# Optimization experiments

Hardware: AMD Instinct MI355X
Metric: run time of the kernel (lower is better)

Reference implementation:

```python
"""One layer of a hybrid decoder trunk: parallel DSA-style sparse attention and RWKV-7 time-mixing branches with a Griffin-style gated merge, then a SwiGLU FFN, a Gemma-3n-style per-layer embedding, and a final RMSNorm.

Inputs:
  x         (BATCH, SEQ, D_MODEL) float32  residual stream
  p         (DEPTH, BATCH, SEQ, D_PLE) float32  per-layer input embeddings
  positions (BATCH, SEQ) int32  rotary positions
  plus all learned parameters, each stacked with a leading DEPTH axis.
Output: (BATCH, SEQ, D_MODEL).
"""
import jax, jax.numpy as jnp
from jax import lax

D_MODEL = 4096
BATCH = 2
SEQ = 8192
DEPTH = 1

N_HEADS_A = 16
HEAD_DIM_A = 128
N_KV_A = 4
D_A = N_HEADS_A * HEAD_DIM_A
KV_DIM = N_KV_A * HEAD_DIM_A
N_HEADS_IDX = 16
HEAD_DIM_IDX = 128
D_IDX_Q = N_HEADS_IDX * HEAD_DIM_IDX
TOPK_MAX = 256
Q_BLOCK = 128
ROPE_THETA = 10000.0
HEAD_DIM_B = 64
D_B = 2048
N_HEADS_B = D_B // HEAD_DIM_B
LORA_DECAY = 96
LORA_A = 96
LORA_GATE = 256
GN_EPS = 64e-5
IN_SIZES = (D_A, KV_DIM, KV_DIM, D_IDX_Q, HEAD_DIM_IDX, N_HEADS_IDX, D_B, D_B, D_B)
D_IN = D_A + 2 * KV_DIM + D_IDX_Q + HEAD_DIM_IDX + N_HEADS_IDX + 3 * D_B
D_FF = ((8 * D_MODEL // 3 + 255) // 256) * 256
D_PLE = 256
RMS_EPS = 1e-6


def _rms(x):
    x32 = x.astype(jnp.float32)
    return (x32 * lax.rsqrt(jnp.mean(x32 * x32, axis=-1, keepdims=True) + RMS_EPS)).astype(x.dtype)


def rmsnorm(x, g):
    return _rms(x) * g


def rope(t, positions):
    d = t.shape[-1]
    inv_freq = ROPE_THETA ** (-jnp.arange(0, d, 2, dtype=jnp.float32) / d)
    ang = positions.astype(jnp.float32)[..., None] * inv_freq
    cos = jnp.cos(ang)[:, :, None, :].astype(t.dtype)
    sin = jnp.sin(ang)[:, :, None, :].astype(t.dtype)
    t1, t2 = t[..., : d // 2], t[..., d // 2:]
    return jnp.concatenate([t1 * cos - t2 * sin, t1 * sin + t2 * cos], axis=-1)


def token_shift(t):
    return jnp.pad(t, ((0, 0), (1, 0), (0, 0)))[:, :-1]


def split_in(proj):
    outs, start = [], 0
    for size in IN_SIZES:
        outs.append(proj[..., start:start + size])
        start += size
    return outs


def dsa_attention(q, k, v, q_idx, k_idx, w_idx):
    """q: (B,S,H,hd); k,v: (B,S,G,hd); q_idx: (B,S,HI,dI); k_idx: (B,S,dI); w_idx: (B,S,HI).
    Indexer I[t,s] = sum_h w[t,h] relu(q_idx[t,h].k_idx[s]); each query keeps top-k causal keys,
    gathers them and runs softmax attention over the gathered set only. Returns (B,S,D_A)."""
    B, S = q.shape[0], q.shape[1]
    topk = min(TOPK_MAX, S // 4)
    nb = S // Q_BLOCK
    key_pos = jnp.arange(S)

    def to_blocks(t):
        return jnp.moveaxis(t.reshape((B, nb, Q_BLOCK) + t.shape[2:]), 1, 0)

    def one_block(args):
        blk, q_blk, qi_blk, wi_blk = args
        q_pos = blk * Q_BLOCK + jnp.arange(Q_BLOCK)
        causal = key_pos[None, :] <= q_pos[:, None]
        logits = jnp.einsum('bqhd,bsd->bqhs', qi_blk, k_idx) * (HEAD_DIM_IDX ** -0.5)
        score = jnp.einsum('bqh,bqhs->bqs', wi_blk, jax.nn.relu(logits)).astype(jnp.float32)
        score = jnp.where(causal[None], score, -jnp.inf)
        _, idx = lax.top_k(score, topk)
        k_sel = jax.vmap(lambda kk, ii: kk[ii])(k, idx)
        v_sel = jax.vmap(lambda vv, ii: vv[ii])(v, idx)
        qg = q_blk.reshape(B, Q_BLOCK, N_KV_A, N_HEADS_A // N_KV_A, HEAD_DIM_A)
        s = jnp.einsum('bqgnd,bqkgd->bqgnk', qg, k_sel).astype(jnp.float32) * (HEAD_DIM_A ** -0.5)
        valid = idx <= q_pos[None, :, None]
        s = jnp.where(valid[:, :, None, None, :], s, -jnp.inf)
        prob = jax.nn.softmax(s, axis=-1).astype(v.dtype)
        o = jnp.einsum('bqgnk,bqkgd->bqgnd', prob, v_sel)
        return o.reshape(B, Q_BLOCK, D_A)

    out = lax.map(one_block, (jnp.arange(nb), to_blocks(q), to_blocks(q_idx), to_blocks(w_idx)))
    return jnp.moveaxis(out, 0, 1).reshape(B, S, D_A)


def rwkv7_time_mix(xn, r, k, v, mu_rkv, mu_wag, w0, w1, w2, a0, a1, a2, g1, g2,
                   k_k, k_a, r_k, ln_w, ln_b):
    """RWKV-7 time mixing. xn: (B,S,D); r,k,v: (B,S,D_B) from the combined projection. Returns (B,S,D_B)."""
    B, S, _ = xn.shape
    dt = xn.dtype
    r = r + (token_shift(r) - r) * mu_rkv[0]
    k = k + (token_shift(k) - k) * mu_rkv[1]
    v = v + (token_shift(v) - v) * mu_rkv[2]
    xx = token_shift(xn) - xn
    xw = xn + xx * mu_wag[0]
    xa = xn + xx * mu_wag[1]
    xg = xn + xx * mu_wag[2]
    w = -jax.nn.softplus(-(w0 + jnp.tanh(xw @ w1) @ w2)) - 0.5
    decay = jnp.exp(-jnp.exp(w.astype(jnp.float32)))
    a = jax.nn.sigmoid(a0 + (xa @ a1) @ a2)
    g = jax.nn.sigmoid(xg @ g1) @ g2
    kk = (k * k_k).astype(jnp.float32).reshape(B, S, N_HEADS_B, HEAD_DIM_B)
    kk = kk / jnp.maximum(jnp.linalg.norm(kk, axis=-1, keepdims=True), 1e-12)
    k = k * (1.0 + (a - 1.0) * k_a)

    def heads(t):
        return jnp.moveaxis(t.astype(jnp.float32).reshape(B, S, N_HEADS_B, HEAD_DIM_B), 1, 0)

    a_h = a.astype(jnp.float32).reshape(B, S, N_HEADS_B, HEAD_DIM_B)
    xs = (heads(r), heads(decay), heads(k), heads(v),
          jnp.moveaxis(-kk, 1, 0), jnp.moveaxis(kk * a_h, 1, 0))

    def step(state, inp):
        r_t, w_t, k_t, v_t, a_t, b_t = inp
        sa = jnp.einsum('bhij,bhj->bhi', state, a_t)
        state = (state * w_t[:, :, None, :] + sa[..., None] * b_t[:, :, None, :]
                 + v_t[..., None] * k_t[:, :, None, :])
        return state, jnp.einsum('bhij,bhj->bhi', state, r_t)

    state0 = jnp.zeros((B, N_HEADS_B, HEAD_DIM_B, HEAD_DIM_B), jnp.float32)
    _, y = lax.scan(step, state0, xs)
    y = jnp.moveaxis(y, 0, 1)
    mu = jnp.mean(y, axis=-1, keepdims=True)
    var = jnp.mean(jnp.square(y - mu), axis=-1, keepdims=True)
    y = ((y - mu) * lax.rsqrt(var + GN_EPS)).reshape(B, S, D_B).astype(dt) * ln_w + ln_b
    rh = r.reshape(B, S, N_HEADS_B, HEAD_DIM_B)
    kh = k.reshape(B, S, N_HEADS_B, HEAD_DIM_B)
    vh = v.reshape(B, S, N_HEADS_B, HEAD_DIM_B)
    bonus = jnp.sum(rh * kh * r_k, axis=-1, keepdims=True) * vh
    return (y + bonus.reshape(B, S, D_B)) * g


def setup_inputs(seed: int = 0) -> dict:
    key = jax.random.key(seed)
    ks = jax.random.split(key, 40)
    L, D = DEPTH, D_MODEL

    def nrm(k, shape, scale):
        return jax.random.normal(k, shape, jnp.float32) * scale

    def uni(k, shape):
        return jax.random.uniform(k, shape, jnp.float32)

    return {
        "x": nrm(ks[0], (BATCH, SEQ, D), 1.0),
        "p": nrm(ks[1], (L, BATCH, SEQ, D_PLE), 1.0),
        "positions": jnp.broadcast_to(jnp.arange(SEQ, dtype=jnp.int32), (BATCH, SEQ)),
        "norm_mix": 1.0 + nrm(ks[2], (L, D), 0.02),
        "w_in": nrm(ks[3], (L, D, D_IN), D ** -0.5),
        "mu_rkv": uni(ks[4], (L, 3, D_B)),
        "mu_wag": uni(ks[5], (L, 3, D)),
        "w0": nrm(ks[6], (L, D_B), 0.5),
        "w1": nrm(ks[7], (L, D, LORA_DECAY), D ** -0.5),
        "w2": nrm(ks[8], (L, LORA_DECAY, D_B), 0.1 * LORA_DECAY ** -0.5),
        "a0": nrm(ks[9], (L, D_B), 0.1),
        "a1": nrm(ks[10], (L, D, LORA_A), D ** -0.5),
        "a2": nrm(ks[11], (L, LORA_A, D_B), 0.1 * LORA_A ** -0.5),
        "g1": nrm(ks[12], (L, D, LORA_GATE), D ** -0.5),
        "g2": nrm(ks[13], (L, LORA_GATE, D_B), LORA_GATE ** -0.5),
        "k_k": 0.85 + nrm(ks[14], (L, D_B), 0.02),
        "k_a": 1.0 + nrm(ks[15], (L, D_B), 0.02),
        "r_k": nrm(ks[16], (L, N_HEADS_B, HEAD_DIM_B), 0.05),
        "ln_w": 1.0 + nrm(ks[17], (L, D_B), 0.02),
        "ln_b": nrm(ks[18], (L, D_B), 0.02),
        "w_pa": nrm(ks[19], (L, D_A, D), D_A ** -0.5),
        "w_pb": nrm(ks[20], (L, D_B, D), D_B ** -0.5),
        "w_gate": nrm(ks[21], (L, D, 2 * D), D ** -0.5),
        "b_gate": nrm(ks[22], (L, 2 * D), 0.02),
        "w_o": nrm(ks[23], (L, D, D), D ** -0.5),
        "norm_ffn": 1.0 + nrm(ks[24], (L, D), 0.02),
        "w_ffn1": nrm(ks[25], (L, D, D_FF), D ** -0.5),
        "w_ffn3": nrm(ks[26], (L, D, D_FF), D ** -0.5),
        "w_ffn2": nrm(ks[27], (L, D_FF, D), D_FF ** -0.5),
        "w_ple_gate": nrm(ks[28], (L, D, D), D ** -0.5),
        "w_ple": nrm(ks[29], (L, D_PLE, D), D_PLE ** -0.5),
        "norm_final": 1.0 + nrm(ks[30], (D,), 0.02),
    }


def reference(x, p, positions, norm_mix, w_in, mu_rkv, mu_wag, w0, w1, w2, a0, a1, a2,
              g1, g2, k_k, k_a, r_k, ln_w, ln_b, w_pa, w_pb, w_gate, b_gate, w_o,
              norm_ffn, w_ffn1, w_ffn3, w_ffn2, w_ple_gate, w_ple, norm_final):
    B, S, _ = x.shape
    h = x
    for i in range(DEPTH):
        xn = rmsnorm(h, norm_mix[i])
        q, k, v, qi, ki, wi, rb, kb, vb = split_in(xn @ w_in[i])
        q = rope(q.reshape(B, S, N_HEADS_A, HEAD_DIM_A), positions)
        k = rope(k.reshape(B, S, N_KV_A, HEAD_DIM_A), positions)
        v = v.reshape(B, S, N_KV_A, HEAD_DIM_A)
        qi = rope(qi.reshape(B, S, N_HEADS_IDX, HEAD_DIM_IDX), positions)
        ki = rope(ki[:, :, None, :], positions)[:, :, 0, :]
        wi = wi * (N_HEADS_IDX ** -0.5)
        y_a = dsa_attention(q, k, v, qi, ki, wi) @ w_pa[i]
        y_b = rwkv7_time_mix(xn, rb, kb, vb, mu_rkv[i], mu_wag[i], w0[i], w1[i], w2[i],
                             a0[i], a1[i], a2[i], g1[i], g2[i], k_k[i], k_a[i], r_k[i],
                             ln_w[i], ln_b[i]) @ w_pb[i]
        gates = jax.nn.sigmoid(xn @ w_gate[i] + b_gate[i])
        g_a, g_b = gates[..., :D_MODEL], gates[..., D_MODEL:]
        h = h + (g_a * y_a + g_b * y_b) @ w_o[i]
        xf = rmsnorm(h, norm_ffn[i])
        h = h + (jax.nn.silu(xf @ w_ffn1[i]) * (xf @ w_ffn3[i])) @ w_ffn2[i]
        h = h + jax.nn.sigmoid(_rms(h) @ w_ple_gate[i]) * (p[i] @ w_ple[i])
    return rmsnorm(h, norm_final)
```

## Files before the change

kernel.hip:

```cpp
#include <hip/hip_runtime.h>
#include <cstdio>
#include <cstdint>
__device__ __forceinline__ int lane_opaque() { int l; asm volatile("v_mbcnt_lo_u32_b32 %0, -1, 0\n\tv_mbcnt_hi_u32_b32 %0, -1, %0" : "=v"(l)); return l; }

namespace pg8 {
#define PG8_LAS __attribute__((address_space(3)))
typedef unsigned short bf16_t;
typedef short bf16x8 __attribute__((ext_vector_type(8)));
typedef float f32x4 __attribute__((ext_vector_type(4)));
typedef unsigned u32x4 __attribute__((ext_vector_type(4)));
constexpr int BM = 256, BK = 64, HALF = 128, HTB = HALF * BK * 2  , STAGE_BYTES = 8 * HTB, NXCD = 8, WGM = 8;

__host__ __device__ __forceinline__ int lds_byte(int r, int c) { const int st = (r >> 4) * 2 + (c >> 5), rr = r & 15, cc = c & 31, ob = rr * 64 + cc * 2; return st * 1024 + (ob ^ (((ob >> 9) & 1) << 5)); }
__host__ __device__ __forceinline__ void stage_rc(int b, int& R, int& C) { const int st = b / 1024, sb = b % 1024, swz = sb ^ (((sb >> 9) & 1) << 5); R = (st >> 1) * 16 + swz / 64; C = (st & 1) * 32 + (swz % 64) / 2; }
__host__ __device__ __forceinline__ int perm32(int rho) { const int n = rho >> 4, i = rho & 15; return 8 * (i >> 2) + 4 * n + (i & 3); }

struct Unit { int pm, pn; };
struct Gemm { const bf16_t* A; const bf16_t* Bt; int M, N, K; };

struct StaticOrder {
    int nM, nN, nwg, G, c;
    __host__ __device__ void init(int M, int N, int G_, int c_) { nM = M / BM; nN = N / BM; nwg = nM * nN; G = G_; c = c_; }
    __host__ __device__ bool next(int i, Unit& u) const {
        const long L = (long)i * G + c; if (L >= nwg) return false;
// ... 427 lines not shown
    float* h; const bf16* pp; const float* ss_in; float* ss_out;
    DI bool keep(const Unit&) const { return false; }
    DI void operator()(f4 (&acc)[2][2][4][2], const Unit& u, int wr, int wc, int fr, int fq) const {
        { const int ln_ = lane_opaque(); fr = ln_ & 15; fq = ln_ >> 4; }
        const int row0 = u.pm * BM + wr * 64 + fr, col0 = u.pn * BM + wc * 32 + 8 * fq;
#pragma unroll
        for (int ai = 0; ai < 2; ++ai)
#pragma unroll
            for (int m = 0; m < 4; ++m) { const int row = row0 + ai * HALF + m * 16; const float r = __builtin_amdgcn_rsqf(ss_in[row] * (1.0f / D) + RMS_EPS); float s = 0.f;
#pragma unroll
                for (int bj = 0; bj < 2; ++bj) { const size_t off = (size_t)row * D + col0 + bj * HALF;
                    f4 p0, p1; unpack8(*(const v4u*)(pp + off), p0, p1);
                    f4 h0 = *(const f4*)(h + off), h1 = *(const f4*)(h + off + 4);
#pragma unroll
                    for (int e = 0; e < 4; ++e) { h0[e] += sigmoidf_(acc[ai][bj][m][0][e] * r) * p0[e]; h1[e] += sigmoidf_(acc[ai][bj][m][1][e] * r) * p1[e]; }
                    *(f4*)(h + off) = h0; *(f4*)(h + off + 4) = h1;
                    s += (h0[0] * h0[0] + h0[1] * h0[1]) + (h0[2] * h0[2] + h0[3] * h0[3]) + (h1[0] * h1[0] + h1[1] * h1[1]) + (h1[2] * h1[2] + h1[3] * h1[3]); }
                s += __shfl_xor(s, 16); s += __shfl_xor(s, 32);
                if (fq == 0) atomicAdd(ss_out + row, s); }
    }
};

struct Stack3Order {
    int G, c;
    DI bool next(int i, Unit& u) const { const int L = i * G + c; if (L >= 1536) return false; const int which = L >> 9, r = L & 511; u.pm = which * 64 + (r & 63); u.pn = which * 8 + (r >> 6); return true; }
    DI void a_ready(const Unit&) const {}
    DI void done(const Unit&) const {}
};
struct ChainOrder {
    pg8::StaticOrder so;
    DI bool next(int i, Unit& u) const { Unit t; if (!so.next(i >> 1, t)) return false; const int which = i & 1; u.pm = which * 64 + t.pm; u.pn = which * 16 + t.pn; return true; }
    DI void a_ready(const Unit&) const {}
    DI void done(const Unit&) const {}
};
}

constexpr size_t MiB = 1u << 20;
constexpr size_t WS_CTL = 0, CTL_ZERO_BYTES = 1 * MiB;
constexpr int CW_TMO = 0, CW_BAR = 4096;
constexpr size_t SS1_OFF = 256 * 1024, SS2_OFF = 320 * 1024, SS3_OFF = 384 * 1024;
constexpr size_t WS_RSTDX = 1 * MiB;
constexpr size_t WS_BONUS = 2 * MiB;
constexpr size_t WS_RCOS = 4 * MiB, WS_RSIN = 8 * MiB;
constexpr size_t WS_WI = 12 * MiB;
constexpr size_t WS_PB = 13 * MiB;
constexpr size_t WS_WPAB = 24 * MiB;
constexpr size_t WS_WO = 56 * MiB, WS_WPG = 88 * MiB;
constexpr size_t WS_WPLE = 120 * MiB;
constexpr size_t WS_WL2 = 122 * MiB;
constexpr size_t WS_R1 = 126 * MiB;
constexpr size_t WS_WCAT = 126 * MiB;
constexpr size_t WS_XB = 288 * MiB;
constexpr size_t WS_SCORE = 126 * MiB;
constexpr size_t WS_IDX = 382 * MiB;
constexpr size_t WS_DECAY = 126 * MiB;
constexpr size_t WS_AOUT = 254 * MiB;
constexpr size_t WS_ALORA = 318 * MiB;
constexpr size_t WS_W13 = 126 * MiB;
constexpr size_t WS_W2 = 298 * MiB;
constexpr size_t WS_Q = 416 * MiB, WS_K = 480 * MiB, WS_V = 496 * MiB, WS_QI = 512 * MiB, WS_KI = 576 * MiB;
constexpr size_t WS_RB = 580 * MiB, WS_KB = 644 * MiB, WS_VB = 708 * MiB, WS_LORA = 772 * MiB, WS_GATES = 804 * MiB;
constexpr size_t WS_Y = 416 * MiB;
constexpr size_t WS_MIX = 416 * MiB;
constexpr size_t WS_H1B = 544 * MiB;
constexpr size_t WS_U = 672 * MiB;
constexpr size_t WS_H2B = 416 * MiB;
constexpr size_t WS_PP = 544 * MiB;
constexpr size_t WS_AO = 1060 * MiB;
constexpr size_t WS_GOUT = 1188 * MiB;
constexpr size_t WS_END = 1252 * MiB;

constexpr int RING_OFF = 0, RING_BYTES = 131072;
constexpr int LDSCTL_OFF = RING_BYTES, MISC_OFF = LDSCTL_OFF + 320;
constexpr int LDS_BYTES = 147456;
constexpr int NWAVES = 8;

struct Args {
    const float* in[32]; float* out; unsigned char* ws; int ph_lo, ph_hi;
};
enum { I_X = 0, I_P, I_POS, I_NORM_MIX, I_W_IN, I_MU_RKV, I_MU_WAG, I_W0, I_W1, I_W2, I_A0, I_A1, I_A2, I_G1, I_G2, I_KK, I_KA, I_RK, I_LNW, I_LNB,
       I_WPA, I_WPB, I_WGATE, I_BGATE, I_WO, I_NORM_FFN, I_WFFN1, I_WFFN3, I_WFFN2, I_WPLEG, I_WPLE, I_NORM_FINAL };

struct TrSrc { const float* p; int ld, col0, nvalid, kvalid; const float* ksc; const float* mu; int mumode; };
DI void tr_item(const TrSrc& s, bf16* WT, int dK, int n0, int k0, LAS unsigned* T, int lane) {
    const int ng = lane & 15, kq = lane >> 4;
    f32x4 v[8][2]; f32x2 sc[8];
    const bool nok = 4 * ng < s.nvalid;
#pragma unroll
    for (int st = 0; st < 8; ++st) { const int k = k0 + 8 * st + 2 * kq;
#pragma unroll
        for (int j = 0; j < 2; ++j) v[st][j] = (nok && k + j < s.kvalid) ? *(const f32x4*)(s.p + (size_t)(k + j) * s.ld + s.col0 + 4 * ng) : (f32x4){0.f, 0.f, 0.f, 0.f};
        f32x2 c = {1.f, 1.f};
        if (s.ksc) c = *(const f32x2*)(s.ksc + k);
        if (s.mumode == 1) { const f32x2 m = *(const f32x2*)(s.mu + k); c = c * (1.0f - m); } else if (s.mumode == 2) { const f32x2 m = *(const f32x2*)(s.mu + k); c = c * m; }
        sc[st] = c; }
#pragma unroll
    for (int st = 0; st < 8; ++st) { const int kp = 4 * st + kq;
#pragma unroll
        for (int i = 0; i < 4; ++i) T[(4 * ng + i) * 32 + (kp ^ (4 * (ng & 7)))] = pk2(v[st][0][i] * sc[st][0], v[st][1][i] * sc[st][1]); }
    LDS_WAIT(); asm volatile("" ::: "memory");
#pragma unroll
    for (int j = 0; j < 8; ++j) { const int n = (lane >> 3) + 8 * j, c = lane & 7;
        *(GAS v4u*)(WT + (size_t)(n0 + n) * dK + k0 + 8 * c) = *(const LAS v4u*)(T + n * 32 + 4 * (c ^ ((n >> 2) & 7))); }
    LDS_WAIT(); asm volatile("" ::: "memory");
}
DI TrSrc src_wcat(const float* const* in, int n0) {
    TrSrc s; s.p = in[I_W_IN]; s.ld = DIN; s.col0 = 0; s.nvalid = 64; s.kvalid = D; s.ksc = in[I_NORM_MIX]; s.mu = nullptr; s.mumode = 0;
    const int tile = n0 >> 8, p = n0 & 255, bj = p >> 7, hh = (p >> 6) & 1;
    if (tile < 8)        s.col0 = 0    + (2 * tile + hh) * 128 + 64 * bj;
    else if (tile < 10)  s.col0 = 2048 + (2 * (tile - 8) + hh) * 128 + 64 * bj;
    else if (tile < 12)  s.col0 = 2560 + (tile - 10) * 256 + p;
    else if (tile < 20)  s.col0 = 3072 + (2 * (tile - 12) + hh) * 128 + 64 * bj;
    else if (tile == 20) { if (hh == 0) s.col0 = 5120 + 64 * bj; else if (bj == 0) { s.col0 = 5248; s.nvalid = 16; } else s.nvalid = 0; }
    else if (tile < 45)  s.col0 = 5264 + (tile - 21) * 256 + p;
    else if (tile < 49)  { const int c = (tile - 45) * 256 + p;
        const int seg = c < 128 ? 0 : c < 256 ? 1 : c < 512 ? 2 : c < 640 ? 3 : c < 768 ? 4 : 5, sbeg = seg == 0 ? 0 : seg == 1 ? 128 : seg == 2 ? 256 : seg == 3 ? 512 : seg == 4 ? 640 : 768;
        const int kind = seg % 3;
        s.p = in[kind == 0 ? I_W1 : (kind == 1 ? I_A1 : I_G1)]; s.ld = kind == 2 ? 256 : 96; s.col0 = c - sbeg; s.mu = in[I_MU_WAG] + kind * D; s.mumode = seg < 3 ? 1 : 2;
        if (kind != 2) s.nvalid = (s.col0 == 0) ? 64 : 32; }
    else { s.p = in[I_WGATE]; s.ld = 2 * D; s.col0 = (tile - 49) * 256 + p; }
    return s;
}
DI TrSrc src_plain(const float* p, int ld, int col0, int kvalid, const float* ksc) { TrSrc s; s.p = p; s.ld = ld; s.col0 = col0; s.nvalid = 64; s.kvalid = kvalid; s.ksc = ksc; s.mu = nullptr; s.mumode = 0; return s; }

DI void convert_set_a(const float* const* in, unsigned char* ws, LAS unsigned* scr, int gw, int NGW, int lane) {
    constexpr int I0 = (NCAT / 64) * (D / 64);
    constexpr int I1 = (D / 64) * (DA / 64);
    constexpr int I3 = (D / 64) * (D / 64);
    constexpr int I5 = (D / 64) * (DPLE / 64);
    constexpr int I6 = (DB / 64) * (256 / 64);
    constexpr int NITEMS = I0 + 2 * I1 + 2 * I3 + I5 + 3 * I6;
    for (int it = gw; it < NITEMS; it += NGW) {
        int r = it;
        if (r < I0) { const int nblk = NCAT / 64, kb = r / nblk, nb = r % nblk; tr_item(src_wcat(in, 64 * nb), (bf16*)(ws + WS_WCAT), D, 64 * nb, 64 * kb, scr, lane); continue; } r -= I0;
        if (r < 2 * I1) { const int w = r / I1; r -= w * I1; const int nblk = D / 64, kb = r / nblk, nb = r % nblk;
            tr_item(src_plain(in[w ? I_WPB : I_WPA], D, 64 * nb, DA, nullptr), (bf16*)(ws + WS_WPAB) + (size_t)w * D * DA, DA, 64 * nb, 64 * kb, scr, lane); continue; } r -= 2 * I1;
        if (r < 2 * I3) { const int w = r / I3; r -= w * I3; const int nblk = D / 64, kb = r / nblk, nb = r % nblk;
            tr_item(src_plain(in[w ? I_WPLEG : I_WO], D, 64 * nb, D, nullptr), (bf16*)(ws + (w ? WS_WPG : WS_WO)), D, 64 * nb, 64 * kb, scr, lane); continue; } r -= 2 * I3;
        if (r < I5) { const int nblk = D / 64, kb = r / nblk, nb = r % nblk; tr_item(src_plain(in[I_WPLE], D, 64 * nb, DPLE, nullptr), (bf16*)(ws + WS_WPLE), DPLE, 64 * nb, 64 * kb, scr, lane); continue; } r -= I5;
        { const int w = r / I6; r -= w * I6; const int nblk = DB / 64, kb = r / nblk, nb = r % nblk;
          tr_item(src_plain(in[w == 0 ? I_W2 : (w == 1 ? I_A2 : I_G2)], DB, 64 * nb, w == 2 ? 256 : 96, nullptr), (bf16*)(ws + WS_WL2) + (size_t)w * DB * 256, 256, 64 * nb, 64 * kb, scr, lane); }
    }
}
DI void convert_set_b(const float* const* in, unsigned char* ws, LAS unsigned* scr, int gw, int NGW, int lane) {
    constexpr int I0 = (N13 / 64) * (D / 64), I1 = (D / 64) * (DFF / 64);
    for (int it = gw; it < I0 + I1; it += NGW) {
        int r = it;
        if (r < I0) { const int nblk = N13 / 64, kb = r / nblk, nb = r % nblk, n0 = 64 * nb, tile = n0 >> 8, p = n0 & 255;
            tr_item(src_plain(in[(p >> 7) ? I_WFFN3 : I_WFFN1], DFF, tile * 128 + (p & 127), D, in[I_NORM_FFN]), (bf16*)(ws + WS_W13), D, n0, 64 * kb, scr, lane); continue; } r -= I0;
        { const int nblk = D / 64, kb = r / nblk, nb = r % nblk; tr_item(src_plain(in[I_WFFN2], D, 64 * nb, DFF, nullptr), (bf16*)(ws + WS_W2), DFF, 64 * nb, 64 * kb, scr, lane); }
    }
}
DI void prologue_rows(const float* const* in, unsigned char* ws, int gw, int NGW, int lane) {
    const float* x = in[I_X]; bf16* xb = (bf16*)(ws + WS_XB); float* rstd = (float*)(ws + WS_RSTDX);
    for (int m = gw; m < M; m += NGW) {
        const GAS f32x4* xr = (const GAS f32x4*)(x + (size_t)m * D) + lane; GAS v2u* o = (GAS v2u*)(xb + (size_t)m * D) + lane; float s = 0.f;
f32x4 xv[16];
#pragma unroll
        for (int j = 0; j < 16; ++j) xv[j] = xr[64 * j];
#pragma unroll
        for (int j = 0; j < 16; ++j) { const f32x4 v = xv[j]; s += (v.x * v.x + v.y * v.y) + (v.z * v.z + v.w * v.w); v2u w; w.x = pk2(v.x, v.y); w.y = pk2(v.z, v.w); o[64 * j] = w; }
        s = wave_sum(s);
        if (lane == 0) rstd[m] = 1.0f / sqrtf(s * (1.0f / D) + RMS_EPS);
    }
    const int* pos = (const int*)in[I_POS]; float* rc = (float*)(ws + WS_RCOS); float* rsn = (float*)(ws + WS_RSIN);
    for (int e = gw * 64 + lane; e < M * 64; e += NGW * 64) {
        const int m = e >> 6, i = e & 63; double inv = 1.0; for (int j = 0; j < i; ++j) inv *= 0.8659643233600653523;
        const double ang = (double)pos[m] * inv;
        const double qd = __builtin_rint(ang * 0.63661977236758134308); const int qi = (int)((long long)qd & 3);
        double r = __builtin_fma(-qd, 1.5707963267948965580, ang); r = __builtin_fma(-qd, 6.1232339957367658860e-17, r);
        const double r2 = r * r;
        const double sn = r * (1.0 + r2 * (-1.0 / 6 + r2 * (1.0 / 120 + r2 * (-1.0 / 5040 + r2 * (1.0 / 362880 + r2 * (-1.0 / 39916800 + r2 * (1.0 / 6227020800.0)))))));
        const double cs = 1.0 + r2 * (-0.5 + r2 * (1.0 / 24 + r2 * (-1.0 / 720 + r2 * (1.0 / 40320 + r2 * (-1.0 / 3628800 + r2 * (1.0 / 479001600.0 + r2 * (-1.0 / 87178291200.0)))))));
        const double c4 = (qi == 0) ? cs : (qi == 1) ? -sn : (qi == 2) ? -cs : sn;
        const double s4 = (qi == 0) ? sn : (qi == 1) ? cs : (qi == 2) ? -sn : -cs;
        rc[e] = (float)c4; rsn[e] = (float)s4;
    }
    const float* p = in[I_P]; bf16* pb = (bf16*)(ws + WS_PB);
    for (int e = gw * 64 + lane; e < M * DPLE / 4; e += NGW * 64) { const f32x4 v = ((const GAS f32x4*)p)[e]; v2u w; w.x = pk2(v.x, v.y); w.y = pk2(v.z, v.w); ((GAS v2u*)pb)[e] = w; }
}
DI void build_alora(unsigned char* ws, int gtid, int NT) {
    const bf16* L = (const bf16*)(ws + WS_LORA); bf16* A = (bf16*)(ws + WS_ALORA);
    for (int e = gtid; e < 3 * M * 32; e += NT) {
        const int which = e / (M * 32), r = e - which * (M * 32), m = r >> 5, j0 = (r & 31) * 8;
        f32x4 o0 = {0.f, 0.f, 0.f, 0.f}, o1 = o0;
        const int width = which == 2 ? 256 : 96, ca = which == 0 ? 0 : (which == 1 ? 128 : 256), cbb = which == 0 ? 512 : (which == 1 ? 640 : 768);
        if (j0 < width) {
            f32x4 c0, c1, p0 = {0.f, 0.f, 0.f, 0.f}, p1 = p0;
            epi::unpack8(*(const v4u*)(L + (size_t)m * LORA_LD + ca + j0), c0, c1);
            if ((m & (SEQ - 1)) != 0) epi::unpack8(*(const v4u*)(L + (size_t)(m - 1) * LORA_LD + cbb + j0), p0, p1);
            o0 = c0 + p0; o1 = c1 + p1;
            if (which == 0) {
#pragma unroll
                for (int t = 0; t < 4; ++t) { o0[t] = 1.0f - 2.0f / (__expf(2.0f * o0[t]) + 1.0f); o1[t] = 1.0f - 2.0f / (__expf(2.0f * o1[t]) + 1.0f); } }
            if (which == 2) {
#pragma unroll
                for (int t = 0; t < 4; ++t) { o0[t] = sigmoidf_(o0[t]); o1[t] = sigmoidf_(o1[t]); } }
        }
        *(v4u*)(A + ((size_t)which * M + m) * 256 + j0) = epi::pack8(o0, o1);
    }
}

constexpr int IDX_TS = 272;
constexpr int IDX_TILE_BYTES = 64 * IDX_TS;
// ... 89 lines not shown
#pragma unroll
            for (int o = 1; o < 64; o <<= 1) { const int v = __shfl_down(S, o); if (lane + o < 64) S += v; }
            const int E = S - T;
            const bool found = (E < kk) && (kk <= S);
            int d = 0, knew = 0;
            if (found) { int run = E;
                if (run + c3 >= kk) { d = 4 * lane + 3; knew = kk - run; } else { run += c3;
                if (run + c2 >= kk) { d = 4 * lane + 2; knew = kk - run; } else { run += c2;
                if (run + c1 >= kk) { d = 4 * lane + 1; knew = kk - run; } else { run += c1; d = 4 * lane; knew = kk - run; } } } }
            const unsigned long long fm = __ballot(found); const int src = fm ? (int)__builtin_ctzll(fm) : 0;
            d = __shfl(d, src); knew = __shfl(knew, src);
            prefix |= ((unsigned)d) << shift; pmask |= 0xffu << shift; kk = knew;
            asm volatile("" ::: "memory");
        }
        int pos = 0, eqt = 0;
#pragma unroll
        for (int j = 0; j < 32; ++j) if (64 * j < n4) {
            bool eq[4], gt[4]; unsigned long long em[4]; int eq_before = eqt;
#pragma unroll
            for (int c = 0; c < 4; ++c) { const unsigned u = key[j][c]; eq[c] = (u == prefix); gt[c] = (u > prefix); em[c] = __ballot(eq[c]); eq_before += __builtin_popcountll(em[c] & lt_mask); }
            bool take[4]; unsigned long long tm[4]; int tk_before = pos, run_eq = eq_before;
#pragma unroll
            for (int c = 0; c < 4; ++c) { take[c] = gt[c] || (eq[c] && run_eq < kk); run_eq += eq[c] ? 1 : 0; tm[c] = __ballot(take[c]); tk_before += __builtin_popcountll(tm[c] & lt_mask); }
            int slot = tk_before;
#pragma unroll
            for (int c = 0; c < 4; ++c) { if (take[c]) { if (slot < TOPK) out[slot] = 256 * j + 4 * lane + c; ++slot; } }
#pragma unroll
            for (int c = 0; c < 4; ++c) { pos += __builtin_popcountll(tm[c]); eqt += __builtin_popcountll(em[c]); }
        }
    }
}

DI void indexer_phase(unsigned char* ws, LAS unsigned char* lds, int wave) {
    float* scratch = (float*)(ws + WS_SCORE) + (size_t)blockIdx.x * 32 * SEQ;
    for (int pr = blockIdx.x; pr < 256; pr += gridDim.x) {
        const int b = pr >> 7, j = pr & 127;
        for (int half = 0; half < 2; ++half) { const int blk = half ? 255 - j : j;
            indexer_unit(ws, lds, b, blk, scratch, wave);
            VM_WAIT(); __syncthreads();
#ifndef REP_SEL
#define REP_SEL 1
#endif
            for (int rs_ = 0; rs_ < REP_SEL; ++rs_) select_unit(ws, lds, b, blk, scratch, wave);
            VM_WAIT(); __syncthreads(); }
    }
}

typedef int v4i __attribute__((ext_vector_type(4)));
#define ATT_FENCE() asm volatile("" ::: "memory")
DI void attn_worker(unsigned char* ws, LAS unsigned char* lds, LAS unsigned* qctr, int wave) {
    const int lane = lane_opaque();
    const bf16* q = (const bf16*)(ws + WS_Q); const bf16* kbuf = (const bf16*)(ws + WS_K); const bf16* vbuf = (const bf16*)(ws + WS_V);
    const int* idx = (const int*)(ws + WS_IDX); bf16* ao = (bf16*)(ws + WS_AO);
    LAS int* idl = (LAS int*)(lds + wave * 5120); LAS float* pl = (LAS float*)(lds + wave * 5120 + 1024);
    const int G = gridDim.x, bg = blockIdx.x & 7, b = bg >> 2, g = bg & 3;
    const int nbk = (G - bg + 7) >> 3, rank = blockIdx.x >> 3, nq = (SEQ - rank + nbk - 1) / nbk;
    const int kr = lane & 15, kq = lane >> 4;
    const int kg = lane >> 4, dg = lane & 15;
    const bf16* kbase = kbuf + (size_t)(b * SEQ) * KVD + g * 128 + 8 * kq;
    const bf16* vbase = vbuf + (size_t)(b * SEQ) * KVD + g * 128 + 8 * dg;
    int qn; { unsigned v_ = 0u; if (lane == 0) v_ = __hip_atomic_fetch_add(qctr, 1u, __ATOMIC_RELAXED, __HIP_MEMORY_SCOPE_WORKGROUP); qn = __builtin_amdgcn_readfirstlane((int)v_); }
    int ixg[4]; bf16x8 qf[4];
    if (qn < nq) { const int mq = b * SEQ + rank + nbk * qn;
#pragma unroll
        for (int c = 0; c < 4; ++c) ixg[c] = idx[(size_t)mq * TOPK + lane + 64 * c];
#pragma unroll
        for (int ks = 0; ks < 4; ++ks) { if (kr < 4) qf[ks] = *(const bf16x8*)(q + (size_t)mq * DA + (4 * g + kr) * 128 + 32 * ks + 8 * kq); else qf[ks] = (bf16x8){0, 0, 0, 0, 0, 0, 0, 0}; } }
    while (qn < nq) {
        const int t = rank + nbk * qn, mq = b * SEQ + t, nvalid = (t + 1 < TOPK) ? t + 1 : TOPK;
#pragma unroll
        for (int c = 0; c < 4; ++c) idl[lane + 64 * c] = ixg[c];
        LDS_WAIT(); ATT_FENCE();
        int qn2; { unsigned v_ = 0u; if (lane == 0) v_ = __hip_atomic_fetch_add(qctr, 1u, __ATOMIC_RELAXED, __HIP_MEMORY_SCOPE_WORKGROUP); qn2 = __builtin_amdgcn_readfirstlane((int)v_); }
        if (qn2 < nq) { const int mq2 = b * SEQ + rank + nbk * qn2;
#pragma unroll
            for (int c = 0; c < 4; ++c) ixg[c] = idx[(size_t)mq2 * TOPK + lane + 64 * c]; }
        ATT_FENCE();
        int kidx[16];
#pragma unroll
        for (int kt = 0; kt < 16; ++kt) kidx[kt] = idl[64 * (kr >> 2) + 4 * kt + (kr & 3)];
        f32x4 s[16]; bf16x8 kf[3][2][4];
#pragma unroll
        for (int hg = 0; hg < 2; ++hg) {
#pragma unroll
            for (int j = 0; j < 2; ++j) { const bf16* kp = kbase + (size_t)kidx[2 * hg + j] * KVD;
#pragma unroll
                for (int ks = 0; ks < 4; ++ks) kf[hg][j][ks] = *(const bf16x8*)(kp + 32 * ks); }
            ATT_FENCE(); }
#pragma unroll
        for (int hg = 0; hg < 8; ++hg) {
            if (hg + 2 < 8) {
#pragma unroll
                for (int j = 0; j < 2; ++j) { const bf16* kp = kbase + (size_t)kidx[2 * (hg + 2) + j] * KVD;
#pragma unroll
                    for (int ks = 0; ks < 4; ++ks) kf[(hg + 2) % 3][j][ks] = *(const bf16x8*)(kp + 32 * ks); }
                ATT_FENCE(); }
#pragma unroll
            for (int j = 0; j < 2; ++j) { f32x4 a = {0.f, 0.f, 0.f, 0.f};
#pragma unroll
                for (int ks = 0; ks < 4; ++ks) a = __builtin_amdgcn_mfma_f32_16x16x32_bf16(kf[hg % 3][j][ks], qf[ks], a, 0, 0, 0);
                s[2 * hg + j] = a; }
        }
        if (qn2 < nq && kr < 4) { const int mq2 = b * SEQ + rank + nbk * qn2;
#pragma unroll
            for (int ks = 0; ks < 4; ++ks) qf[ks] = *(const bf16x8*)(q + (size_t)mq2 * DA + (4 * g + kr) * 128 + 32 * ks + 8 * kq); }
        ATT_FENCE();
        v4i ix[3][2]; v4u vv[3][8];
// ... 110 lines not shown
    unsigned spins = 0;
    while ((unsigned)__builtin_amdgcn_readfirstlane(__hip_atomic_load(p, __ATOMIC_RELAXED, __HIP_MEMORY_SCOPE_WORKGROUP)) < v) { __builtin_amdgcn_s_sleep(1); if (++spins > (1u << 24)) break; }
    asm volatile("" ::: "memory");
}
constexpr int SC_YW_OFF = 2 * SC_BUF_BYTES;
constexpr int SC_NSCAN = 2, SC_NLOAD = 2;

DI void scan_task(const float* const* in, unsigned char* ws, float* y, LAS unsigned char* lds, LAS unsigned* ctr, int task, int wave) {
    const int lane = lane_opaque();
    float* bonus = (float*)(ws + WS_BONUS);
    constexpr int NCHUNK = SEQ / SC_STEPS;
    const int bh = task >> 2, qr = task & 3, b = bh >> 5, h = bh & 31;
    if (wave < SC_NSCAN) {
        const int rl = lane >> 3, cg = lane & 7, vrow = 8 * wave + rl;
        f32x4 s0 = {0.f, 0.f, 0.f, 0.f}, s1 = s0;
        LAS float* yb = (LAS float*)(lds + SC_YW_OFF + wave * 1024);
        for (int c = 0; c < NCHUNK; ++c) {
            lds_wait_ge(ctr, (unsigned)(c + 1)); lds_wait_ge(ctr + 1, (unsigned)(c + 1));
            const LAS unsigned char* buf = lds + (c & 1) * SC_BUF_BYTES;
            ScanVec A, B; scan_ld(A, (const LAS float*)buf, cg, vrow);
#pragma unroll 2
            for (int s = 0; s < SC_STEPS; s += 2) {
                scan_ld(B, (const LAS float*)(buf + (s + 1) * SC_STEP_BYTES), cg, vrow);
                const float y0 = scan_step(s0, s1, A);
                if (s + 2 < SC_STEPS) scan_ld(A, (const LAS float*)(buf + (s + 2) * SC_STEP_BYTES), cg, vrow);
                const float y1 = scan_step(s0, s1, B);
                if (cg == 0) { yb[s * 8 + rl] = y0; yb[(s + 1) * 8 + rl] = y1; }
            }
            lds_signal(ctr + 2 + wave, lane);
            { const int s = lane >> 1, hf = lane & 1, t = c * SC_STEPS + s;
              *(f32x4*)(y + (size_t)(b * SEQ + t) * DB + h * HDB + 16 * qr + 8 * wave + 4 * hf) = *(const LAS f32x4*)(yb + s * 8 + 4 * hf); }
            asm volatile("s_waitcnt lgkmcnt(0)" ::: "memory");
        }
    } else if (wave < SC_NSCAN + SC_NLOAD) {
        const int lw = wave - SC_NSCAN, rl = lane >> 4, cg = lane & 15, col0 = h * HDB + 4 * cg;
        ScanConst C; C.mu_r = *(const f32x4*)(in[I_MU_RKV] + col0); C.mu_k = *(const f32x4*)(in[I_MU_RKV] + DB + col0); C.mu_v = *(const f32x4*)(in[I_MU_RKV] + 2 * DB + col0);
        C.kkw = *(const f32x4*)(in[I_KK] + col0); C.kaw = *(const f32x4*)(in[I_KA] + col0); C.rkw = *(const f32x4*)(in[I_RK] + col0);
        ScanRaw R[4];
#pragma unroll
        for (int p = 0; p < 4; ++p) scan_issue(R[p], ws, b, h, 4 * (lw + 2 * p) + rl, cg);
        for (int c = 0; c < NCHUNK; ++c) {
            if (c >= 2) { lds_wait_ge(ctr + 2, (unsigned)(c - 1)); lds_wait_ge(ctr + 3, (unsigned)(c - 1)); }
            LAS float* base = (LAS float*)(lds + (c & 1) * SC_BUF_BYTES); const int t0 = c * SC_STEPS;
#pragma unroll
            for (int p = 0; p < 4; ++p) { const int st = 4 * (lw + 2 * p) + rl;
                scan_emit(R[p], C, base + st * (SC_STEP_BYTES / 4), cg, qr, qr == 0 ? bonus + (size_t)(b * SEQ + t0 + st) * NHB + h : nullptr);
                if (c + 1 < NCHUNK) scan_issue(R[p], ws, b, h, t0 + SC_STEPS + st, cg); }
            lds_signal(ctr + lw, lane);
        }
    }
}

constexpr int ATT_LDS_OFF = 90112;
DI void scan_attn_phase(const float* const* in, unsigned char* ws, float* y, LAS unsigned char* lds, LAS unsigned* ctr, int wave, int lane) {
    bool first = true;
    for (int task = blockIdx.x; task < BATCH * NHB * 4 || first; task += gridDim.x) {
        __syncthreads();
        if (wave == 0 && lane_opaque() == 0) { ((LAS v4u*)ctr)[0] = (v4u){0u, 0u, 0u, 0u}; ((LAS v4u*)ctr)[1] = (v4u){0u, 0u, 0u, 0u}; }
        __syncthreads();
        if (task < BATCH * NHB * 4) scan_task(in, ws, y, lds, ctr, task, wave);
        if (first) attn_worker(ws, lds + ATT_LDS_OFF, ctr + 4, wave);
        first = false;
    }
}

DI void gn_phase(const float* const* in, unsigned char* ws, const float* y, int gw, int NGW, int lane) {
    const bf16* vb = (const bf16*)(ws + WS_VB); const bf16* gout = (const bf16*)(ws + WS_GOUT);
    const float* bonus = (const float*)(ws + WS_BONUS); bf16* ro = (bf16*)(ws + WS_AO) + (size_t)M * DB;
    const int per = (M * 8 + NGW - 1) / NGW, it0 = gw * per, it1 = (it0 + per < M * 8) ? it0 + per : M * 8;
    const int hh = lane >> 4, cg = lane & 15;
#pragma unroll 2
    for (int it = it0; it < it1; ++it) {
        const int m = it >> 3, h = (it & 7) * 4 + hh, col = h * HDB + 4 * cg; const size_t o = (size_t)m * DB + col;
        const f32x4 yv = *(const f32x4*)(y + o);
        const f32x4 vc = bf4(*(const v2u*)(vb + o)), g4 = bf4(*(const v2u*)(gout + o));
        f32x4 vp = {0.f, 0.f, 0.f, 0.f}; if (m & (SEQ - 1)) vp = bf4(*(const v2u*)(vb + o - DB));
        const float bc = bonus[(size_t)m * NHB + h];
        const f32x4 lw = *(const f32x4*)(in[I_LNW] + col), lb = *(const f32x4*)(in[I_LNB] + col), muv = *(const f32x4*)(in[I_MU_RKV] + 2 * DB + col);
        const float mean = red16((yv[0] + yv[1]) + (yv[2] + yv[3])) * (1.0f / 64.0f); const f32x4 d = yv - mean;
        const float var = red16((d[0] * d[0] + d[1] * d[1]) + (d[2] * d[2] + d[3] * d[3])) * (1.0f / 64.0f);
        const f32x4 yn = d * (1.0f / sqrtf(var + GN_EPS)) * lw + lb;
        const f32x4 v1 = vc + (vp - vc) * muv;
        const f32x4 res = (yn + v1 * bc) * g4;
        v2u w; w.x = pk2(res[0], res[1]); w.y = pk2(res[2], res[3]);
        *(v2u*)(ro + o) = w;
    }
}

DI void final_phase(const float* const* in, unsigned char* ws, float* out, int gw, int NGW, int lane) {
    const float* ss3 = (const float*)(ws + SS3_OFF); const float* nf = in[I_NORM_FINAL];
    for (int m = gw; m < M; m += NGW) { const float r = 1.0f / sqrtf(ss3[m] * (1.0f / D) + RMS_EPS);
        GAS f32x4* o = (GAS f32x4*)(out + (size_t)m * D) + lane; const GAS f32x4* g = (const GAS f32x4*)nf + lane;
#pragma unroll 4
        for (int j = 0; j < 16; ++j) { f32x4 v = o[64 * j]; const f32x4 gg = g[64 * j]; v = v * r * gg; o[64 * j] = v; } }
}

#ifndef MK_N_LAUNCHES
#define MK_N_LAUNCHES 1
#endif
constexpr int N_PHASES = 13;
#ifndef REP_P2
#define REP_P2 1
#endif
#ifndef REP_P3
#define REP_P3 1
#endif
#ifndef REP_P6
#define REP_P6 1
#endif
#ifndef REP_P7
#define REP_P7 1
#endif
#ifndef REP_P10
#define REP_P10 1
#endif
#ifndef REP_C
#define REP_C 1
#endif
#ifndef PG8_SP2
#define PG8_SP2 true
#endif
#ifndef PG8_ALIGN
#define PG8_ALIGN true
#endif

__global__ void __launch_bounds__(NWAVES * 64, 2) hybrid_fwd(Args args) {
    extern __shared__ __attribute__((aligned(16))) unsigned char lds_raw[];
    LAS unsigned char* lds = (LAS unsigned char*)lds_raw;
    volatile LAS unsigned* MISC = (volatile LAS unsigned*)(lds + MISC_OFF);
    const int wave = __builtin_amdgcn_readfirstlane(threadIdx.x >> 6);
    const int G = gridDim.x, gw = blockIdx.x * NWAVES + wave, NGW = G * NWAVES;
    unsigned char* ws = args.ws; const float* const* in = args.in;
    { const int tid0 = wave * 64 + lane_opaque(); for (int u = tid0; u < (LDS_BYTES - LDSCTL_OFF) / 4; u += NWAVES * 64) ((LAS unsigned*)(lds + LDSCTL_OFF))[u] = 0u; }
    __syncthreads();
    unsigned* ctl = (unsigned*)(ws + WS_CTL);
    XcdBarrier bar; bar.bar = ctl + CW_BAR; bar.x = 0; bar.st = nullptr;
    const bool multi = (args.ph_hi - args.ph_lo) > 1;
    if (multi) bar = xcd_barrier_post(ctl + CW_BAR, MISC + 8, wave == 0 && lane_opaque() == 0);
    const int lo = args.ph_lo, hi = args.ph_hi;
#ifndef PHASE_MASK
#define PHASE_MASK 0x3fff
#endif
#define IN(k) ((((PHASE_MASK) >> (k)) & 1) && lo <= (k) && (k) < hi)
#define SEAM(k) do { if (IN(k) && IN((k) + 1)) xcd_barrier(bar, wave == 0 && lane_opaque() == 0); } while (0)
#define LANE lane_opaque()
    LAS unsigned* scr = (LAS unsigned*)(lds + RING_OFF + wave * 16384);

    if (IN(0)) { const int lane = LANE; for (int rep = 0; rep < REP_C; ++rep) { convert_set_a(in, ws, scr, gw, NGW, lane); prologue_rows(in, ws, gw, NGW, lane); } }
    SEAM(0);
    if (IN(1)) {
        pg8::Gemm g{(const bf16*)(ws + WS_XB), (const bf16*)(ws + WS_WCAT), M, NCAT, D}; pg8::StaticOrder S; S.init(M, NCAT, G, (int)blockIdx.x);
        epi::InProj E{(bf16*)(ws + WS_Q), (bf16*)(ws + WS_K), (bf16*)(ws + WS_V), (bf16*)(ws + WS_QI), (bf16*)(ws + WS_KI), (bf16*)(ws + WS_RB), (bf16*)(ws + WS_KB), (bf16*)(ws + WS_VB),
                      (bf16*)(ws + WS_LORA), (bf16*)(ws + WS_GATES), (float*)(ws + WS_WI), (const float*)(ws + WS_RSTDX), (const float*)(ws + WS_RCOS), (const float*)(ws + WS_RSIN)};
        pg8::gemm_phase<epi::InProj, pg8::StaticOrder, PG8_ALIGN, PG8_SP2>(lds + RING_OFF, g, S, E, wave);
    }
    SEAM(1);
    if (IN(2)) { for (int rep = 0; rep < REP_P2; ++rep) indexer_phase(ws, lds + RING_OFF, wave); }
    SEAM(2);
    if (IN(4)) build_alora(ws, blockIdx.x * (NWAVES * 64) + wave * 64 + LANE, G * NWAVES * 64);
    SEAM(4);
    if (IN(5)) {
        int k256 = 256; asm volatile("" : "+s"(k256));
        pg8::Gemm g{(const bf16*)(ws + WS_ALORA), (const bf16*)(ws + WS_WL2), 3 * M, 3 * DB, k256}; epi::Stack3Order S{G, (int)blockIdx.x};
        epi::LoraUp E{(float*)(ws + WS_DECAY), (bf16*)(ws + WS_AOUT), (bf16*)(ws + WS_GOUT), in[I_W0], in[I_A0]};
        pg8::gemm_phase<epi::LoraUp, epi::Stack3Order, PG8_ALIGN, PG8_SP2>(lds + RING_OFF, g, S, E, wave);
    }
    SEAM(5);
    if (IN(6)) { for (int rep = 0; rep < REP_P6; ++rep) scan_attn_phase(in, ws, args.out, lds + RING_OFF, (LAS unsigned*)(lds + MISC_OFF + 64), wave, LANE); }
    SEAM(6);
    if (IN(7)) { for (int rep = 0; rep < REP_P7; ++rep) gn_phase(in, ws, args.out, gw, NGW, LANE); }
    if (IN(7)) { const int lane = LANE; __syncthreads(); for (int rep = 0; rep < REP_C; ++rep) convert_set_b(in, ws, scr, gw, NGW, lane); }
    SEAM(7);
    if (IN(8)) {
        pg8::Gemm g{(const bf16*)(ws + WS_AO), (const bf16*)(ws + WS_WPAB), 2 * M, 2 * D, DA}; epi::ChainOrder S; S.so.init(M, D, G, (int)blockIdx.x);
        epi::GateMix E{(const bf16*)(ws + WS_GATES), in[I_BGATE], (bf16*)(ws + WS_MIX)};
        pg8::gemm_phase<epi::GateMix, epi::ChainOrder, PG8_ALIGN, PG8_SP2>(lds + RING_OFF, g, S, E, wave);
    }
    SEAM(8);
    if (IN(9)) {
        pg8::Gemm g{(const bf16*)(ws + WS_MIX), (const bf16*)(ws + WS_WO), M, D, D}; pg8::StaticOrder S; S.init(M, D, G, (int)blockIdx.x);
        epi::Resid E{in[I_X], args.out, (bf16*)(ws + WS_H1B), (float*)(ws + SS1_OFF)};
        pg8::gemm_phase<epi::Resid, pg8::StaticOrder, PG8_ALIGN, PG8_SP2>(lds + RING_OFF, g, S, E, wave);
    }
    SEAM(9);
    if (IN(10)) {
        pg8::Gemm g{(const bf16*)(ws + WS_H1B), (const bf16*)(ws + WS_W13), M, N13, D}; pg8::StaticOrder S; S.init(M, N13, G, (int)blockIdx.x);
        epi::FfnUp E{(const float*)(ws + SS1_OFF), (bf16*)(ws + WS_U)};
        pg8::gemm_phase<epi::FfnUp, pg8::StaticOrder, PG8_ALIGN, PG8_SP2>(lds + RING_OFF, g, S, E, wave);
#if REP_P10 > 1
        pg8::gemm_phase<epi::FfnUp, pg8::StaticOrder, PG8_ALIGN, PG8_SP2>(lds + RING_OFF, g, S, E, wave);
#endif
    }
    SEAM(10);
    if (IN(11)) {
        { pg8::Gemm g{(const bf16*)(ws + WS_U), (const bf16*)(ws + WS_W2), M, D, DFF}; pg8::StaticOrder S; S.init(M, D, G, (int)blockIdx.x);
          epi::Resid E{args.out, args.out, (bf16*)(ws + WS_H2B), (float*)(ws + SS2_OFF)};
          pg8::gemm_phase<epi::Resid, pg8::StaticOrder, PG8_ALIGN, PG8_SP2>(lds + RING_OFF, g, S, E, wave); }
        { int k256 = 256; asm volatile("" : "+s"(k256));
          pg8::Gemm g{(const bf16*)(ws + WS_PB), (const bf16*)(ws + WS_WPLE), M, D, k256}; pg8::StaticOrder S; S.init(M, D, G, (int)blockIdx.x);
          epi::StoreBf E{(bf16*)(ws + WS_PP), D};
          pg8::gemm_phase<epi::StoreBf, pg8::StaticOrder, PG8_ALIGN, PG8_SP2>(lds + RING_OFF, g, S, E, wave); }
    }
    SEAM(11);
    if (IN(12)) {
        pg8::Gemm g{(const bf16*)(ws + WS_H2B), (const bf16*)(ws + WS_WPG), M, D, D}; pg8::StaticOrder S; S.init(M, D, G, (int)blockIdx.x);
        epi::PleGate E{args.out, (const bf16*)(ws + WS_PP), (const float*)(ws + SS2_OFF), (float*)(ws + SS3_OFF)};
        pg8::gemm_phase<epi::PleGate, pg8::StaticOrder, PG8_ALIGN, PG8_SP2>(lds + RING_OFF, g, S, E, wave);
    }
    SEAM(12);
    if (IN(13)) final_phase(in, ws, args.out, gw, NGW, LANE);
#undef IN
#undef SEAM
#undef LANE
}

extern "C" void kernel_launch(void* const* d_in, const int* in_sizes, int n_in, void* d_out, int out_size, void* d_ws, size_t ws_size, hipStream_t stream) {
    static int grid = 0;
    if (grid == 0) {
        if (n_in != 32 || in_sizes[0] != M * D || out_size != M * D || ws_size < WS_END) { fprintf(stderr, "kernel_launch: unexpected shapes: n_in %d in0 %d out %d ws %zu (need %zu)\n", n_in, n_in > 0 ? in_sizes[0] : -1, out_size, ws_size, (size_t)WS_END); grid = -1; return; }
        int dev = 0, cus = 0, per_cu = 0;
        if (hipGetDevice(&dev) != hipSuccess || hipDeviceGetAttribute(&cus, hipDeviceAttributeMultiprocessorCount, dev) != hipSuccess) { grid = -1; return; }
// ... 18 lines not shown
```

Baseline: 10.11 ms.

## Overlap weight conversions with scan/attention phase using idle attention waves

Moves the bf16 transpose-conversion of w_pa/w_pb, w_o, w_ple_gate, w_ple and w_ffn2 out of the serial convert phases and into the scan/attention phase. Waves 3+ pick up these items from a per-workgroup atomic counter once they finish their attention work. Workspace offsets and per-wave LDS slices are rearranged so these weights and the index buffer don't collide with live data. The goal is to hide conversion time behind the imbalanced attention/scan phase, at the cost of more LDS and memory-bandwidth contention during that phase.

```diff
diff --git a/kernel.hip b/kernel.hip
--- a/kernel.hip
+++ b/kernel.hip
@@ -503,12 +503,12 @@
 constexpr size_t WS_WCAT = 126 * MiB;
 constexpr size_t WS_XB = 288 * MiB;
 constexpr size_t WS_SCORE = 126 * MiB;
-constexpr size_t WS_IDX = 382 * MiB;
+constexpr size_t WS_IDX = 1252 * MiB;
 constexpr size_t WS_DECAY = 126 * MiB;
 constexpr size_t WS_AOUT = 254 * MiB;
 constexpr size_t WS_ALORA = 318 * MiB;
 constexpr size_t WS_W13 = 126 * MiB;
-constexpr size_t WS_W2 = 298 * MiB;
+constexpr size_t WS_W2 = 318 * MiB;
 constexpr size_t WS_Q = 416 * MiB, WS_K = 480 * MiB, WS_V = 496 * MiB, WS_QI = 512 * MiB, WS_KI = 576 * MiB;
 constexpr size_t WS_RB = 580 * MiB, WS_KB = 644 * MiB, WS_VB = 708 * MiB, WS_LORA = 772 * MiB, WS_GATES = 804 * MiB;
 constexpr size_t WS_Y = 416 * MiB;
@@ -519,7 +519,7 @@
 constexpr size_t WS_PP = 544 * MiB;
 constexpr size_t WS_AO = 1060 * MiB;
 constexpr size_t WS_GOUT = 1188 * MiB;
-constexpr size_t WS_END = 1252 * MiB;
+constexpr size_t WS_END = 1268 * MiB;
 
 constexpr int RING_OFF = 0, RING_BYTES = 131072;
 constexpr int LDSCTL_OFF = RING_BYTES, MISC_OFF = LDSCTL_OFF + 320;
@@ -576,31 +576,34 @@
 
 DI void convert_set_a(const float* const* in, unsigned char* ws, LAS unsigned* scr, int gw, int NGW, int lane) {
     constexpr int I0 = (NCAT / 64) * (D / 64);
-    constexpr int I1 = (D / 64) * (DA / 64);
-    constexpr int I3 = (D / 64) * (D / 64);
-    constexpr int I5 = (D / 64) * (DPLE / 64);
     constexpr int I6 = (DB / 64) * (256 / 64);
-    constexpr int NITEMS = I0 + 2 * I1 + 2 * I3 + I5 + 3 * I6;
+    constexpr int NITEMS = I0 + 3 * I6;
     for (int it = gw; it < NITEMS; it += NGW) {
         int r = it;
         if (r < I0) { const int nblk = NCAT / 64, kb = r / nblk, nb = r % nblk; tr_item(src_wcat(in, 64 * nb), (bf16*)(ws + WS_WCAT), D, 64 * nb, 64 * kb, scr, lane); continue; } r -= I0;
-        if (r < 2 * I1) { const int w = r / I1; r -= w * I1; const int nblk = D / 64, kb = r / nblk, nb = r % nblk;
-            tr_item(src_plain(in[w ? I_WPB : I_WPA], D, 64 * nb, DA, nullptr), (bf16*)(ws + WS_WPAB) + (size_t)w * D * DA, DA, 64 * nb, 64 * kb, scr, lane); continue; } r -= 2 * I1;
-        if (r < 2 * I3) { const int w = r / I3; r -= w * I3; const int nblk = D / 64, kb = r / nblk, nb = r % nblk;
-            tr_item(src_plain(in[w ? I_WPLEG : I_WO], D, 64 * nb, D, nullptr), (bf16*)(ws + (w ? WS_WPG : WS_WO)), D, 64 * nb, 64 * kb, scr, lane); continue; } r -= 2 * I3;
-        if (r < I5) { const int nblk = D / 64, kb = r / nblk, nb = r % nblk; tr_item(src_plain(in[I_WPLE], D, 64 * nb, DPLE, nullptr), (bf16*)(ws + WS_WPLE), DPLE, 64 * nb, 64 * kb, scr, lane); continue; } r -= I5;
         { const int w = r / I6; r -= w * I6; const int nblk = DB / 64, kb = r / nblk, nb = r % nblk;
           tr_item(src_plain(in[w == 0 ? I_W2 : (w == 1 ? I_A2 : I_G2)], DB, 64 * nb, w == 2 ? 256 : 96, nullptr), (bf16*)(ws + WS_WL2) + (size_t)w * DB * 256, 256, 64 * nb, 64 * kb, scr, lane); }
     }
 }
+constexpr int A1_I1 = (D / 64) * (DA / 64), A1_I3 = (D / 64) * (D / 64), A1_I5 = (D / 64) * (DPLE / 64), A1_NITEMS = 2 * A1_I1 + 2 * A1_I3 + A1_I5;
+DI void convert_a1_item(const float* const* in, unsigned char* ws, LAS unsigned* scr, int it, int lane) {
+    int r = it;
+    if (r < 2 * A1_I1) { const int w = r / A1_I1; r -= w * A1_I1; const int nblk = D / 64, kb = r / nblk, nb = r % nblk;
+        tr_item(src_plain(in[w ? I_WPB : I_WPA], D, 64 * nb, DA, nullptr), (bf16*)(ws + WS_WPAB) + (size_t)w * D * DA, DA, 64 * nb, 64 * kb, scr, lane); return; } r -= 2 * A1_I1;
+    if (r < 2 * A1_I3) { const int w = r / A1_I3; r -= w * A1_I3; const int nblk = D / 64, kb = r / nblk, nb = r % nblk;
+        tr_item(src_plain(in[w ? I_WPLEG : I_WO], D, 64 * nb, D, nullptr), (bf16*)(ws + (w ? WS_WPG : WS_WO)), D, 64 * nb, 64 * kb, scr, lane); return; } r -= 2 * A1_I3;
+    { const int nblk = D / 64, kb = r / nblk, nb = r % nblk; tr_item(src_plain(in[I_WPLE], D, 64 * nb, DPLE, nullptr), (bf16*)(ws + WS_WPLE), DPLE, 64 * nb, 64 * kb, scr, lane); }
+}
 DI void convert_set_b(const float* const* in, unsigned char* ws, LAS unsigned* scr, int gw, int NGW, int lane) {
-    constexpr int I0 = (N13 / 64) * (D / 64), I1 = (D / 64) * (DFF / 64);
-    for (int it = gw; it < I0 + I1; it += NGW) {
-        int r = it;
-        if (r < I0) { const int nblk = N13 / 64, kb = r / nblk, nb = r % nblk, n0 = 64 * nb, tile = n0 >> 8, p = n0 & 255;
-            tr_item(src_plain(in[(p >> 7) ? I_WFFN3 : I_WFFN1], DFF, tile * 128 + (p & 127), D, in[I_NORM_FFN]), (bf16*)(ws + WS_W13), D, n0, 64 * kb, scr, lane); continue; } r -= I0;
-        { const int nblk = D / 64, kb = r / nblk, nb = r % nblk; tr_item(src_plain(in[I_WFFN2], D, 64 * nb, DFF, nullptr), (bf16*)(ws + WS_W2), DFF, 64 * nb, 64 * kb, scr, lane); }
-    }
+    constexpr int I0 = (N13 / 64) * (D / 64);
+    for (int it = gw; it < I0; it += NGW) {
+        const int nblk = N13 / 64, kb = it / nblk, nb = it % nblk, n0 = 64 * nb, tile = n0 >> 8, p = n0 & 255;
+        tr_item(src_plain(in[(p >> 7) ? I_WFFN3 : I_WFFN1], DFF, tile * 128 + (p & 127), D, in[I_NORM_FFN]), (bf16*)(ws + WS_W13), D, n0, 64 * kb, scr, lane);
+    }
+}
+constexpr int W2_NITEMS = (D / 64) * (DFF / 64);
+DI void convert_w2_item(const float* const* in, unsigned char* ws, LAS unsigned* scr, int it, int lane) {
+    const int nblk = D / 64, kb = it / nblk, nb = it % nblk; tr_item(src_plain(in[I_WFFN2], D, 64 * nb, DFF, nullptr), (bf16*)(ws + WS_W2), DFF, 64 * nb, 64 * kb, scr, lane);
 }
 DI void prologue_rows(const float* const* in, unsigned char* ws, int gw, int NGW, int lane) {
     const float* x = in[I_X]; bf16* xb = (bf16*)(ws + WS_XB); float* rstd = (float*)(ws + WS_RSTDX);
@@ -796,7 +799,7 @@
     const int lane = lane_opaque();
     const bf16* q = (const bf16*)(ws + WS_Q); const bf16* kbuf = (const bf16*)(ws + WS_K); const bf16* vbuf = (const bf16*)(ws + WS_V);
     const int* idx = (const int*)(ws + WS_IDX); bf16* ao = (bf16*)(ws + WS_AO);
-    LAS int* idl = (LAS int*)(lds + wave * 5120); LAS float* pl = (LAS float*)(lds + wave * 5120 + 1024);
+    LAS int* idl = (LAS int*)(lds); LAS float* pl = (LAS float*)(lds + 1024);
     const int G = gridDim.x, bg = blockIdx.x & 7, b = bg >> 2, g = bg & 3;
     const int nbk = (G - bg + 7) >> 3, rank = blockIdx.x >> 3, nq = (SEQ - rank + nbk - 1) / nbk;
     const int kr = lane & 15, kq = lane >> 4;
@@ -1013,14 +1016,23 @@
 }
 
 constexpr int ATT_LDS_OFF = 90112;
-DI void scan_attn_phase(const float* const* in, unsigned char* ws, float* y, LAS unsigned char* lds, LAS unsigned* ctr, int wave, int lane) {
+constexpr int ATT_LDS_OFF2 = 132096;
+DI void scan_attn_phase(const float* const* in, unsigned char* ws, float* y, LAS unsigned char* lds, LAS unsigned char* lds_all, LAS unsigned* ctr, int wave) {
     bool first = true;
     for (int task = blockIdx.x; task < BATCH * NHB * 4 || first; task += gridDim.x) {
         __syncthreads();
         if (wave == 0 && lane_opaque() == 0) { ((LAS v4u*)ctr)[0] = (v4u){0u, 0u, 0u, 0u}; ((LAS v4u*)ctr)[1] = (v4u){0u, 0u, 0u, 0u}; }
         __syncthreads();
         if (task < BATCH * NHB * 4) scan_task(in, ws, y, lds, ctr, task, wave);
-        if (first) attn_worker(ws, lds + ATT_LDS_OFF, ctr + 4, wave);
+        if (first) {
+            LAS unsigned char* mine = wave >= 3 ? lds + ATT_LDS_OFF + (wave - 3) * 8192 : lds_all + ATT_LDS_OFF2 + wave * 5120;
+            attn_worker(ws, mine, ctr + 4, wave);
+            if (wave >= 3) { const int lane = lane_opaque(); constexpr int NSIDE = A1_NITEMS + W2_NITEMS; const int nmine = (NSIDE - (int)blockIdx.x + (int)gridDim.x - 1) / (int)gridDim.x;
+                for (;;) { unsigned v_ = 0u; if (lane == 0) v_ = __hip_atomic_fetch_add(ctr + 5, 1u, __ATOMIC_RELAXED, __HIP_MEMORY_SCOPE_WORKGROUP);
+                    const int i = __builtin_amdgcn_readfirstlane((int)v_); if (i >= nmine) break;
+                    const int it = (int)blockIdx.x + i * (int)gridDim.x;
+                    if (it < A1_NITEMS) convert_a1_item(in, ws, (LAS unsigned*)mine, it, lane); else convert_w2_item(in, ws, (LAS unsigned*)mine, it - A1_NITEMS, lane); } }
+        }
         first = false;
     }
 }
@@ -1127,7 +1139,7 @@
         pg8::gemm_phase<epi::LoraUp, epi::Stack3Order, PG8_ALIGN, PG8_SP2>(lds + RING_OFF, g, S, E, wave);
     }
     SEAM(5);
-    if (IN(6)) { for (int rep = 0; rep < REP_P6; ++rep) scan_attn_phase(in, ws, args.out, lds + RING_OFF, (LAS unsigned*)(lds + MISC_OFF + 64), wave, LANE); }
+    if (IN(6)) { for (int rep = 0; rep < REP_P6; ++rep) scan_attn_phase(in, ws, args.out, lds + RING_OFF, lds, (LAS unsigned*)(lds + MISC_OFF + 64), wave); }
     SEAM(6);
     if (IN(7)) { for (int rep = 0; rep < REP_P7; ++rep) gn_phase(in, ws, args.out, gw, NGW, LANE); }
     if (IN(7)) { const int lane = LANE; __syncthreads(); for (int rep = 0; rep < REP_C; ++rep) convert_set_b(in, ws, scr, gw, NGW, lane); }
```

Result: no change. 10.04 ms (-0.7%).
